# Performance work log

Hardware: AMD Instinct MI355X
Metric: run time of the kernel (lower is better)

Reference implementation:

```python
import math
import jax
import jax.numpy as jnp
from jax import lax
import numpy as np

D_MODEL = 1024
BATCH = 4
SEQ = 8192
DEPTH = 2

GRID_W = 64
HEAD_DIM = 64
N_BRANCH = 4
BRANCH_W = 256
Q_BLOCK = 128
ROPE_THETA = 10000.0
EPS = 1e-6
NEG_INF = -1e30

MLA_HEADS = 4
MLA_Q_LORA = 256
MLA_KV_LORA = 128
MLA_NOPE = 64
MLA_ROPE = 32
MLA_V = 64

GQA_HEADS = 4
GQA_KV_HEADS = 2

DIL_PATTERNS = ((128, 1), (512, 4), (2048, 16))
DIL_GROUPS = 3
DIL_HEADS = 4

WIN_HEADS = 4
WIN_KV_HEADS = 2
WIN_HALF = 128
WIN_BLOCK = 128

T5_BUCKETS = 32
T5_MAX_DIST = 1024
T5_HEADS = DIL_GROUPS * DIL_HEADS + WIN_HEADS

IN_WIDTHS = (
    MLA_Q_LORA, MLA_KV_LORA, MLA_ROPE,
    GQA_HEADS * HEAD_DIM, GQA_KV_HEADS * HEAD_DIM, GQA_KV_HEADS * HEAD_DIM,
    DIL_GROUPS * DIL_HEADS * HEAD_DIM, DIL_GROUPS * DIL_HEADS * HEAD_DIM, DIL_GROUPS * DIL_HEADS * HEAD_DIM,
    WIN_HEADS * HEAD_DIM, WIN_KV_HEADS * HEAD_DIM, WIN_KV_HEADS * HEAD_DIM,
    N_BRANCH * BRANCH_W,
    N_BRANCH * D_MODEL,
)
IN_WIDTH = sum(IN_WIDTHS)


def rms_norm(x, g):
    xf = x.astype(jnp.float32)
    y = xf * lax.rsqrt(jnp.mean(xf * xf, axis=-1, keepdims=True) + EPS)
    return (y * g.astype(jnp.float32)).astype(x.dtype)


def rope_angles(pos, dim):
    inv = ROPE_THETA ** (-jnp.arange(0, dim, 2, dtype=jnp.float32) / dim)
    return pos.astype(jnp.float32)[:, None] * inv[None, :]


def apply_rope(x, ang):
    half = x.shape[-1] // 2
    xf = x.astype(jnp.float32)
    cos = jnp.cos(ang)[None, :, None, :]
    sin = jnp.sin(ang)[None, :, None, :]
    x1, x2 = xf[..., :half], xf[..., half:]
    return jnp.concatenate([x1 * cos - x2 * sin, x1 * sin + x2 * cos], axis=-1).astype(x.dtype)


def axial_rope(x, ang_row, ang_col):
    half = x.shape[-1] // 2
    return jnp.concatenate([apply_rope(x[..., :half], ang_row), apply_rope(x[..., half:], ang_col)], axis=-1)


def t5_bucket(rel):
    nb = T5_BUCKETS // 2
    max_exact = nb // 2
    n = jnp.abs(rel)
    nf = jnp.maximum(n, 1).astype(jnp.float32)
    large = max_exact + (jnp.log(nf / max_exact) / math.log(T5_MAX_DIST / max_exact)
                         * (nb - max_exact)).astype(jnp.int32)
    large = jnp.minimum(large, nb - 1)
    return jnp.where(rel > 0, nb, 0) + jnp.where(n < max_exact, n, large)


def band_t5_bias(table, block, stride, head_lo, hk, g):
    offs = jnp.arange(3 * block)[None, :] - block - jnp.arange(block)[:, None]
    bias = table[t5_bucket(offs * stride)][..., head_lo:head_lo + hk * g]
    return jnp.transpose(bias, (2, 0, 1)).reshape(hk, g, block, 3 * block).astype(jnp.float32)


def dense_attention(q, k, v):
    b, s, hk, g, d = q.shape
    scale = d ** -0.5
    nblk = s // Q_BLOCK
    qb = jnp.moveaxis(q.reshape(b, nblk, Q_BLOCK, hk, g, d), 1, 0)

    def attend(q_blk):
        logits = jnp.einsum("bqkgd,bskd->bkgqs", q_blk, k).astype(jnp.float32) * scale
        p = jax.nn.softmax(logits, axis=-1).astype(v.dtype)
        return jnp.einsum("bkgqs,bskd->bqkgd", p, v)

    out = lax.map(attend, qb)
    return jnp.moveaxis(out, 0, 1).reshape(b, s, hk, g, v.shape[-1])


def banded_attention(q, k, v, half_window, block, bias, sink):
    b, L, hk, g, d = q.shape
    dv = v.shape[-1]
    scale = d ** -0.5
    nblk = -(-L // block)
    lp = nblk * block
    pad = lp - L
    qp = jnp.pad(q, ((0, 0), (0, pad), (0, 0), (0, 0), (0, 0)))
    kp = jnp.pad(k, ((0, 0), (block, block + pad), (0, 0), (0, 0)))
    vp = jnp.pad(v, ((0, 0), (block, block + pad), (0, 0), (0, 0)))
    valid = jnp.pad(jnp.ones((L,), dtype=bool), (block, block + pad)).reshape(nblk + 2, block)
    kb = kp.reshape(b, nblk + 2, block, hk, d)
    vb = vp.reshape(b, nblk + 2, block, hk, dv)
    kband = jnp.concatenate([kb[:, :-2], kb[:, 1:-1], kb[:, 2:]], axis=2)
    vband = jnp.concatenate([vb[:, :-2], vb[:, 1:-1], vb[:, 2:]], axis=2)
    kvalid = jnp.concatenate([valid[:-2], valid[1:-1], valid[2:]], axis=1)
    offs = jnp.arange(3 * block)[None, :] - block - jnp.arange(block)[:, None]
    mask = (jnp.abs(offs) <= half_window)[None, :, :] & kvalid[:, None, :]
    qb = qp.reshape(b, nblk, block, hk, g, d)
    logits = jnp.einsum("bnqkgd,bnskd->bnkgqs", qb, kband).astype(jnp.float32) * scale + bias
    logits = jnp.where(mask[None, :, None, None], logits, NEG_INF)
    m = jnp.max(logits, axis=-1, keepdims=True)
    if sink is not None:
        sk = sink.astype(jnp.float32)[None, None, :, :, None, None]
        m = jnp.maximum(m, sk)
        e = jnp.exp(logits - m)
        ssum = jnp.sum(e, axis=-1, keepdims=True) + jnp.exp(sk - m)
    else:
        e = jnp.exp(logits - m)
        ssum = jnp.sum(e, axis=-1, keepdims=True)
    p = (e / ssum).astype(v.dtype)
    out = jnp.einsum("bnkgqs,bnskd->bnqkgd", p, vband).reshape(b, lp, hk, g, dv)[:, :L]
    lse = (m + jnp.log(ssum))[..., 0]
    lse = jnp.transpose(lse, (0, 1, 4, 2, 3)).reshape(b, lp, hk, g)[:, :L]
    return out, lse


def dilated_group(q, k, v, dilation, half_steps, bias):
    b, s, h, d = q.shape
    L = s // dilation

    def to_sub(t):
        return t.reshape(b, L, dilation, h, d).transpose(0, 2, 1, 3, 4).reshape(b * dilation, L, h, d)

    out, lse = banded_attention(to_sub(q)[:, :, :, None, :], to_sub(k), to_sub(v),
                                half_steps, half_steps, bias, None)
    out = out[:, :, :, 0].reshape(b, dilation, L, h, d).transpose(0, 2, 1, 3, 4).reshape(b, s, h, d)
    lse = lse[..., 0].reshape(b, dilation, L, h).transpose(0, 2, 1, 3).reshape(b, s, h)
    return out, lse


def setup_inputs(seed: int = 0) -> dict:
    key = jax.random.key(seed)
    ks = jax.random.split(key, 16)
    f32 = jnp.float32

    def nrm(k, shape, scale):
        return jax.random.normal(k, shape, f32) * scale

    def gain(k, shape):
        return 1.0 + 0.05 * jax.random.normal(k, shape, f32)

    return {
        "x": nrm(ks[0], (BATCH, SEQ, D_MODEL), 1.0),
        "norm_g": gain(ks[1], (DEPTH, D_MODEL)),
        "w_in": nrm(ks[2], (DEPTH, D_MODEL, IN_WIDTH), D_MODEL ** -0.5),
        "mla_q_norm_g": gain(ks[3], (DEPTH, MLA_Q_LORA)),
        "mla_kv_norm_g": gain(ks[4], (DEPTH, MLA_KV_LORA)),
        "w_mla_q_up": nrm(ks[5], (DEPTH, MLA_Q_LORA, MLA_HEADS * (MLA_NOPE + MLA_ROPE)), MLA_Q_LORA ** -0.5),
        "w_mla_kv_up": nrm(ks[6], (DEPTH, MLA_KV_LORA, MLA_HEADS * (MLA_NOPE + MLA_V)), MLA_KV_LORA ** -0.5),
        "gqa_q_norm_g": gain(ks[7], (DEPTH, HEAD_DIM)),
        "gqa_k_norm_g": gain(ks[8], (DEPTH, HEAD_DIM)),
        "win_sink": nrm(ks[9], (DEPTH, WIN_HEADS), 0.5),
        "t5_table": nrm(ks[10], (T5_BUCKETS, T5_HEADS), 0.2),
        "w_branch": nrm(ks[11], (DEPTH, N_BRANCH, BRANCH_W, D_MODEL), BRANCH_W ** -0.5),
        "w_out": nrm(ks[12], (DEPTH, D_MODEL, D_MODEL), D_MODEL ** -0.5),
        "final_norm_g": gain(ks[13], (D_MODEL,)),
    }


def reference(x, norm_g, w_in, mla_q_norm_g, mla_kv_norm_g, w_mla_q_up, w_mla_kv_up,
              gqa_q_norm_g, gqa_k_norm_g, win_sink, t5_table, w_branch, w_out, final_norm_g):
    b, s, _ = x.shape
    rows = s // GRID_W
    pos = jnp.arange(s, dtype=jnp.int32)
    row_idx = jnp.repeat(jnp.arange(rows, dtype=jnp.int32), GRID_W)
    col_idx = jnp.tile(jnp.arange(GRID_W, dtype=jnp.int32), rows)
    ang_1d = rope_angles(pos, MLA_ROPE)
    ang_row = rope_angles(row_idx, HEAD_DIM // 2)
    ang_col = rope_angles(col_idx, HEAD_DIM // 2)

    dil_bias = [band_t5_bias(t5_table, w // (2 * r), r, gi * DIL_HEADS, DIL_HEADS, 1)
                for gi, (w, r) in enumerate(DIL_PATTERNS)]
    g_win = WIN_HEADS // WIN_KV_HEADS
    win_bias = band_t5_bias(t5_table, WIN_BLOCK, 1, DIL_GROUPS * DIL_HEADS, WIN_KV_HEADS, g_win)
    split_at = np.cumsum(IN_WIDTHS)[:-1].tolist()
    g_gqa = GQA_HEADS // GQA_KV_HEADS

    for l in range(DEPTH):
        xn = rms_norm(x, norm_g[l])
        proj = xn @ w_in[l]
        (a_q, a_kv, a_kr, b_q, b_k, b_v, c_q, c_k, c_v,
         d_q, d_k, d_v, gate_path, merge_logits) = jnp.split(proj, split_at, axis=-1)

        cq = rms_norm(a_q, mla_q_norm_g[l])
        qa = (cq @ w_mla_q_up[l]).reshape(b, s, MLA_HEADS, MLA_NOPE + MLA_ROPE)
        q_a = jnp.concatenate([qa[..., :MLA_NOPE], apply_rope(qa[..., MLA_NOPE:], ang_1d)], axis=-1)
        ckv = rms_norm(a_kv, mla_kv_norm_g[l])
        kv = (ckv @ w_mla_kv_up[l]).reshape(b, s, MLA_HEADS, MLA_NOPE + MLA_V)
        k_rope = apply_rope(a_kr[:, :, None, :], ang_1d)
        k_a = jnp.concatenate([kv[..., :MLA_NOPE],
                               jnp.broadcast_to(k_rope, (b, s, MLA_HEADS, MLA_ROPE))], axis=-1)
        y_a = dense_attention(q_a[:, :, :, None, :], k_a, kv[..., MLA_NOPE:]).reshape(b, s, MLA_HEADS * MLA_V)

        q_b = axial_rope(rms_norm(b_q.reshape(b, s, GQA_HEADS, HEAD_DIM), gqa_q_norm_g[l]), ang_row, ang_col)
        k_b = axial_rope(rms_norm(b_k.reshape(b, s, GQA_KV_HEADS, HEAD_DIM), gqa_k_norm_g[l]), ang_row, ang_col)
        y_b = dense_attention(q_b.reshape(b, s, GQA_KV_HEADS, g_gqa, HEAD_DIM), k_b,
                              b_v.reshape(b, s, GQA_KV_HEADS, HEAD_DIM)).reshape(b, s, GQA_HEADS * HEAD_DIM)

        cq5 = c_q.reshape(b, s, DIL_GROUPS, DIL_HEADS, HEAD_DIM)
        ck5 = c_k.reshape(b, s, DIL_GROUPS, DIL_HEADS, HEAD_DIM)
        cv5 = c_v.reshape(b, s, DIL_GROUPS, DIL_HEADS, HEAD_DIM)
        outs, lses = [], []
        for gi, (w, r) in enumerate(DIL_PATTERNS):
            o, lse = dilated_group(cq5[:, :, gi], ck5[:, :, gi], cv5[:, :, gi], r, w // (2 * r), dil_bias[gi])
            outs.append(o)
            lses.append(lse)
        alpha = jax.nn.softmax(jnp.stack(lses, axis=0), axis=0)
        y_c = jnp.sum(alpha[..., None] * jnp.stack(outs, axis=0).astype(jnp.float32), axis=0)
        y_c = y_c.astype(x.dtype).reshape(b, s, DIL_HEADS * HEAD_DIM)

        y_d, _ = banded_attention(d_q.reshape(b, s, WIN_KV_HEADS, g_win, HEAD_DIM),
                                  d_k.reshape(b, s, WIN_KV_HEADS, HEAD_DIM),
                                  d_v.reshape(b, s, WIN_KV_HEADS, HEAD_DIM),
                                  WIN_HALF, WIN_BLOCK, win_bias,
                                  win_sink[l].reshape(WIN_KV_HEADS, g_win))
        y_d = y_d.reshape(b, s, WIN_HEADS * HEAD_DIM)

        y = jnp.concatenate([y_a, y_b, y_c, y_d], axis=-1) * jax.nn.silu(gate_path)
        branch = jnp.einsum("bsnc,ncd->bsnd", y.reshape(b, s, N_BRANCH, BRANCH_W), w_branch[l])
        gates = jax.nn.sigmoid(merge_logits.reshape(b, s, N_BRANCH, D_MODEL))
        x = x + jnp.sum(gates * branch, axis=2) @ w_out[l]

    return rms_norm(x, final_norm_g)
```

## Files before the change

kernel.hip:

```cpp
#include <hip/hip_runtime.h>
#include <hip/hip_cooperative_groups.h>
#include <cstdio>
namespace cg = cooperative_groups;

typedef unsigned short bf16_t;
using bf16x8 = __attribute__((ext_vector_type(8))) short;
using f32x4 = __attribute__((ext_vector_type(4))) float;
using u32x4 = __attribute__((ext_vector_type(4))) unsigned;
using f32x16 = __attribute__((ext_vector_type(16))) float;
using bf16x4 = __attribute__((ext_vector_type(4))) short;
#define DI __device__ __forceinline__

constexpr int SEQ = 8192;
constexpr int PW = 4864;
constexpr int C_BQ = 0, C_BK = 256, C_BV = 384, C_CQ = 512, C_CK = 1280, C_CV = 2048, C_DQ = 2816, C_DK = 3072,
              C_DV = 3200, C_GATE = 3328, C_AQ = 4352, C_AKV = 4608, C_AKR = 4736;
constexpr int C_MERGED = 512;

struct Params {
  const float* x; const float* norm_g; const float* w_in; const float* q_norm_g; const float* kv_norm_g;
  const float* w_q_up; const float* w_kv_up; const float* gq_g; const float* gk_g; const float* sink;
  const float* t5; const float* w_branch; const float* w_out; const float* final_g;
  float* out; char* ws;
};
// ... 137 lines not shown
    float4 v[4]; float ss = 0.f;
#pragma unroll
    for (int j = 0; j < 4; ++j) { v[j] = s[lane + 64 * j]; ss += v[j].x * v[j].x + v[j].y * v[j].y + v[j].z * v[j].z + v[j].w * v[j].w; }
    ss = wave_sum(ss);
    float sc = rsqrtf(ss * (1.0f / 1024.0f) + 1e-6f);
#pragma unroll
    for (int j = 0; j < 4; ++j) {
      float4 gg = ((const float4*)g)[lane + 64 * j];
      uint2 o; o.x = pack2(v[j].x * sc * gg.x, v[j].y * sc * gg.y); o.y = pack2(v[j].z * sc * gg.z, v[j].w * sc * gg.w);
      *(uint2*)(dst + row * 1024 + (lane + 64 * j) * 4) = o;
    }
  }
}
DI void norm_rows_f32(float* io, const float* __restrict__ g, int item) {
  const int lane = otid() & 63, wid = otid() >> 6;
  for (int i = 0; i < 8; ++i) {
    size_t row = (size_t)item * 32 + wid * 8 + i;
    float4* s = (float4*)(io + row * 1024);
    float4 v[4]; float ss = 0.f;
#pragma unroll
    for (int j = 0; j < 4; ++j) { v[j] = s[lane + 64 * j]; ss += v[j].x * v[j].x + v[j].y * v[j].y + v[j].z * v[j].z + v[j].w * v[j].w; }
    ss = wave_sum(ss);
    float sc = rsqrtf(ss * (1.0f / 1024.0f) + 1e-6f);
#pragma unroll
    for (int j = 0; j < 4; ++j) {
      float4 gg = ((const float4*)g)[lane + 64 * j];
      float4 o; o.x = v[j].x * sc * gg.x; o.y = v[j].y * sc * gg.y; o.z = v[j].z * sc * gg.z; o.w = v[j].w * sc * gg.w;
      s[lane + 64 * j] = o;
    }
  }
}

constexpr int LLD = 72;
constexpr int GST = 128 * LLD;
template <int NT>
DI void gemm_mainloop(f32x4 (&acc)[4][NT], const bf16_t* A, int lda, const bf16_t* Bt, int ldb, int K, bf16_t* sA, bf16_t* sB) {
  constexpr int NB = NT;
  const int tid = otid(), lane = tid & 63, wid = tid >> 6;
  const int wm = wid >> 1, wn = wid & 1, fr = lane & 15, fq = lane >> 4;
  u32x4 ra[4], rb[NB];
  const int nk = K >> 6;
  const bf16_t* ap = A + (size_t)(tid >> 3) * lda + (tid & 7) * 8;
  const bf16_t* bp = Bt + (size_t)(tid >> 3) * ldb + (tid & 7) * 8;
  const int so = (tid >> 3) * LLD + (tid & 7) * 8;
#define GLOAD(ko) do { \
    _Pragma("unroll") for (int i = 0; i < 4; ++i) ra[i] = *(const u32x4*)(ap + (size_t)(32 * i) * lda + (ko)); \
    _Pragma("unroll") for (int i = 0; i < NB; ++i) rb[i] = *(const u32x4*)(bp + (size_t)(32 * i) * ldb + (ko)); } while (0)
#define GSTORE(st) do { \
    _Pragma("unroll") for (int i = 0; i < 4; ++i) *(u32x4*)(sA + (st) * GST + so + 32 * i * LLD) = ra[i]; \
    _Pragma("unroll") for (int i = 0; i < NB; ++i) *(u32x4*)(sB + (st) * GST + so + 32 * i * LLD) = rb[i]; } while (0)
  __syncthreads();
  GLOAD(0); GSTORE(0);
  if (nk > 1) GLOAD(64);
  __syncthreads();
  for (int kt = 0; kt < nk; ++kt) {
    const int cur = kt & 1;
    if (kt + 1 < nk) { GSTORE(cur ^ 1); if (kt + 2 < nk) GLOAD((kt + 2) * 64); }
    const bf16_t* cA = sA + cur * GST; const bf16_t* cB = sB + cur * GST;
#pragma unroll
    for (int ks = 0; ks < 2; ++ks) {
      bf16x8 af[4], bfr[NT];
#pragma unroll
      for (int mi = 0; mi < 4; ++mi) af[mi] = *(const bf16x8*)(cA + (wm * 64 + mi * 16 + fr) * LLD + ks * 32 + fq * 8);
#pragma unroll
      for (int ni = 0; ni < NT; ++ni) bfr[ni] = *(const bf16x8*)(cB + (wn * NT * 16 + ni * 16 + fr) * LLD + ks * 32 + fq * 8);
#pragma unroll
      for (int mi = 0; mi < 4; ++mi)
#pragma unroll
        for (int ni = 0; ni < NT; ++ni) acc[mi][ni] = __builtin_amdgcn_mfma_f32_16x16x32_bf16(bfr[ni], af[mi], acc[mi][ni], 0, 0, 0);
    }
    __syncthreads();
  }
#undef GLOAD
#undef GSTORE
}
template <int NT>
DI void zero_acc(f32x4 (&acc)[4][NT]) {
#pragma unroll
  for (int mi = 0; mi < 4; ++mi)
#pragma unroll
    for (int ni = 0; ni < NT; ++ni) acc[mi][ni] = f32x4{0.f, 0.f, 0.f, 0.f};
}

DI void inproj_tile(const Params& p, int l, int tile, char* smem) {
  bf16_t* sA = (bf16_t*)smem; bf16_t* sB = sA + 2 * GST;
  const int mt = tile & 255, nt = tile >> 8;
  f32x4 acc[4][4]; zero_acc<4>(acc);
  gemm_mainloop<4>(acc, P_XN + (size_t)mt * 128 * 1024, 1024, P_W1T + ((size_t)l * 4864 + nt * 128) * 1024, 1024, 1024, sA, sB);
  const int lane = otid() & 63, wid = otid() >> 6, wm = wid >> 1, wn = wid & 1, fr = lane & 15, fq = lane >> 4;
#pragma unroll
  for (int mi = 0; mi < 4; ++mi)
#pragma unroll
    for (int ni = 0; ni < 4; ++ni) {
      size_t row = (size_t)mt * 128 + wm * 64 + mi * 16 + fr; int col = nt * 128 + wn * 64 + ni * 16 + fq * 4;
      uint2 o; o.x = pack2(acc[mi][ni][0], acc[mi][ni][1]); o.y = pack2(acc[mi][ni][2], acc[mi][ni][3]);
      *(uint2*)(P_PROJ + row * PW + col) = o;
    }
}

DI void row_scales(const bf16_t* A, int lda, int K, float* sRow) {
  const int row = otid() >> 1, half = otid() & 1;
  const int per = K >> 1;
  const bf16_t* a = A + (size_t)row * lda + half * per;
  float ss = 0.f;
  for (int c = 0; c < per; c += 8) {
    uint4 u = *(const uint4*)(a + c);
    float f;
// ... 99 lines not shown
  bf16x4 r; asm volatile("ds_read_b64_tr_b16 %0, %1 offset:%2" : "=&v"(r) : "v"(addr), "i"(OFF) : "memory"); return r;
}
DI float half_swap_max(float v) {
  auto rr = __builtin_amdgcn_permlane32_swap(__float_as_uint(v), __float_as_uint(v), false, false);
  return fmaxf(__uint_as_float(rr[0]), __uint_as_float(rr[1]));
}
DI float half_swap_sum(float v) {
  auto rr = __builtin_amdgcn_permlane32_swap(__float_as_uint(v), __float_as_uint(v), false, false);
  return __uint_as_float(rr[0]) + __uint_as_float(rr[1]);
}
DI bf16x8 pack8(const f32x16& p, int base) {
  u32x4 w = {pack2(p[base + 0], p[base + 1]), pack2(p[base + 2], p[base + 3]), pack2(p[base + 4], p[base + 5]), pack2(p[base + 6], p[base + 7])};
  return __builtin_bit_cast(bf16x8, w);
}
template <int DB, int VLD> DI void pv_block(f32x16& o, unsigned vb, bf16x8 pb0, bf16x8 pb1, bf16x8 pb2, bf16x8 pb3) {
  constexpr int RB = VLD * 2;
  bf16x4 l0 = tr_read<0 * RB + 64 * DB>(vb), h0 = tr_read<8 * RB + 64 * DB>(vb);
  bf16x4 l1 = tr_read<16 * RB + 64 * DB>(vb), h1 = tr_read<24 * RB + 64 * DB>(vb);
  bf16x4 l2 = tr_read<32 * RB + 64 * DB>(vb), h2 = tr_read<40 * RB + 64 * DB>(vb);
  bf16x4 l3 = tr_read<48 * RB + 64 * DB>(vb), h3 = tr_read<56 * RB + 64 * DB>(vb);
  asm volatile("s_waitcnt lgkmcnt(0)" ::: "memory"); __builtin_amdgcn_sched_barrier(0);
  o = MFMA32(__builtin_shufflevector(l0, h0, 0, 1, 2, 3, 4, 5, 6, 7), pb0, o);
  o = MFMA32(__builtin_shufflevector(l1, h1, 0, 1, 2, 3, 4, 5, 6, 7), pb1, o);
  o = MFMA32(__builtin_shufflevector(l2, h2, 0, 1, 2, 3, 4, 5, 6, 7), pb2, o);
  o = MFMA32(__builtin_shufflevector(l3, h3, 0, 1, 2, 3, 4, 5, 6, 7), pb3, o);
}
DI f32x16 splat16(float v) { f32x16 r;
#pragma unroll
  for (int i = 0; i < 16; ++i) r[i] = v;
  return r; }

template <int DQK>
DI void attn_dense_mfma(const bf16_t* Qb, int ldq, const bf16_t* Kb, int ldk, const bf16_t* Vb, int ldv, bf16_t* gate_io, char* smem, bool store) {
  constexpr int NS = DQK / 16, KLD = DQK + 8, VLD = 72, CPR = DQK / 8, NKC = (64 * CPR) / 256;
  constexpr int KBYTES = 64 * KLD * 2, VBYTES = 64 * VLD * 2;
  char* sKc = smem; char* sVc = smem + 2 * KBYTES;
  const int tid = otid(), lane = tid & 63, wid = tid >> 6, r = lane & 31, h = lane >> 5;
  bf16x8 qf[NS];
#pragma unroll
  for (int s = 0; s < NS; ++s) qf[s] = *(const bf16x8*)(Qb + (size_t)(wid * 32 + r) * ldq + 16 * s + 8 * h);
  int krow[NKC], kcc[NKC];
#pragma unroll
  for (int i = 0; i < NKC; ++i) { int c = tid + 256 * i; krow[i] = c / CPR; kcc[i] = c % CPR; }
  const int vrow0 = tid >> 3, vcc = tid & 7;
  u32x4 rk[NKC], rv[2];
#define DLOAD(k0) do { \
    _Pragma("unroll") for (int i = 0; i < NKC; ++i) rk[i] = *(const u32x4*)(Kb + (size_t)((k0) + krow[i]) * ldk + kcc[i] * 8); \
    rv[0] = *(const u32x4*)(Vb + (size_t)((k0) + vrow0) * ldv + vcc * 8); \
    rv[1] = *(const u32x4*)(Vb + (size_t)((k0) + vrow0 + 32) * ldv + vcc * 8); } while (0)
#define DSTORE(st) do { \
    _Pragma("unroll") for (int i = 0; i < NKC; ++i) *(u32x4*)(sKc + (st) * KBYTES + (krow[i] * KLD + kcc[i] * 8) * 2) = rk[i]; \
    *(u32x4*)(sVc + (st) * VBYTES + (vrow0 * VLD + vcc * 8) * 2) = rv[0]; \
    *(u32x4*)(sVc + (st) * VBYTES + ((vrow0 + 32) * VLD + vcc * 8) * 2) = rv[1]; } while (0)
  const unsigned vb0 = (unsigned)(size_t)sVc + (unsigned)(((4 * h + ((lane & 15) >> 2)) * VLD + 16 * ((lane >> 4) & 1) + 4 * (lane & 3)) * 2);
  f32x16 o0 = splat16(0.f), o1 = splat16(0.f);
  float m_run = 0.f, l_run = 0.f;
  __syncthreads();
  DLOAD(0); DSTORE(0);
  __syncthreads();
  constexpr int NT = SEQ / 64;
  for (int j = 0; j < NT; ++j) {
    const int cur = j & 1;
    if (j + 1 < NT) DLOAD((j + 1) * 64);
    const bf16_t* sK = (const bf16_t*)(sKc + cur * KBYTES);
    f32x16 p0 = splat16(0.f), p1 = splat16(0.f);
#pragma unroll
    for (int s = 0; s < NS; ++s) {
      bf16x8 k0 = *(const bf16x8*)(sK + r * KLD + 16 * s + 8 * h);
      bf16x8 k1 = *(const bf16x8*)(sK + (32 + r) * KLD + 16 * s + 8 * h);
      p0 = MFMA32(k0, qf[s], p0);
      p1 = MFMA32(k1, qf[s], p1);
    }
    float pm = fmaxf(p0[0], p1[0]);
#pragma unroll
    for (int i = 1; i < 16; ++i) pm = fmaxf(pm, fmaxf(p0[i], p1[i]));
    pm = half_swap_max(pm) - m_run;
    if (j == 0 || __any(pm > 8.0f)) {
      float delta;
      if (j == 0) delta = pm;
      else {
        delta = fmaxf(pm, 0.f);
        float alpha = __builtin_amdgcn_exp2f(-delta);
        l_run *= alpha;
#pragma unroll
        for (int i = 0; i < 16; ++i) { o0[i] *= alpha; o1[i] *= alpha; }
      }
      m_run += delta;
    }
    float ls = 0.f;
#pragma unroll
    for (int i = 0; i < 16; ++i) { p0[i] = __builtin_amdgcn_exp2f(p0[i] - m_run); p1[i] = __builtin_amdgcn_exp2f(p1[i] - m_run); ls += p0[i] + p1[i]; }
    l_run += ls;
    bf16x8 pb0 = pack8(p0, 0), pb1 = pack8(p0, 8), pb2 = pack8(p1, 0), pb3 = pack8(p1, 8);
    const unsigned vb = vb0 + cur * VBYTES;
    pv_block<0, VLD>(o0, vb, pb0, pb1, pb2, pb3);
    pv_block<1, VLD>(o1, vb, pb0, pb1, pb2, pb3);
    if (j + 1 < NT) DSTORE(cur ^ 1);
    __syncthreads();
  }
#undef DLOAD
#undef DSTORE
  if (!store) return;
  const float inv = 1.0f / half_swap_sum(l_run);
  bf16_t* grow = gate_io + (size_t)(wid * 32 + r) * PW;
#pragma unroll
  for (int db = 0; db < 2; ++db)
#pragma unroll
    for (int g4 = 0; g4 < 4; ++g4) {
      bf16_t* gp = grow + 32 * db + 8 * g4 + 4 * h;
      uint2 u = *(const uint2*)gp;
      float g[4] = {BLO(u.x), BHI(u.x), BLO(u.y), BHI(u.y)};
      float y[4];
#pragma unroll
      for (int e = 0; e < 4; ++e) { float ov = db == 0 ? o0[4 * g4 + e] : o1[4 * g4 + e]; y[e] = ov * inv * g[e] / (1.0f + __expf(-g[e])); }
      uint2 w; w.x = pack2(y[0], y[1]); w.y = pack2(y[2], y[3]);
      *(uint2*)gp = w;
    }
}
DI void dense_item(const Params& p, int combo, int qblk, char* smem, bool store) {
  const int br = combo >> 4, bh = combo & 15, b = bh >> 2, h = bh & 3;
  const size_t t0 = (size_t)b * SEQ + qblk * 128;
  bf16_t* gate_io = P_PROJ + t0 * PW + C_GATE + br * 256 + h * 64;
  if (br == 0)
    attn_dense_mfma<96>(P_QA + t0 * 384 + h * 96, 384, P_KA + (size_t)b * SEQ * 384 + h * 96, 384, P_VA + (size_t)b * SEQ * 256 + h * 64, 256, gate_io, smem, store);
  else
    attn_dense_mfma<64>(P_PROJ + t0 * PW + C_BQ + h * 64, PW, P_PROJ + (size_t)b * SEQ * PW + C_BK + (h >> 1) * 64, PW,
                        P_PROJ + (size_t)b * SEQ * PW + C_BV + (h >> 1) * 64, PW, gate_io, smem, store);
}

template <int W, bool SINK>
DI void attn_band_mfma(const bf16_t* Qb, size_t ldq, const bf16_t* Kb, const bf16_t* Vb, size_t ldk, int L, int i0,
                       const float* lut_g, float sink2, bf16_t* outp, size_t ldo, float* lse_out, size_t ldl, char* smem) {
  constexpr int NS = 4, KLD = 72, VLD = 72, NTW = (128 + 2 * W) / 64, LUTN = 2 * W + 1;
  constexpr int KBYTES = 64 * KLD * 2, VBYTES = 64 * VLD * 2;
  char* sKc = smem; char* sVc = smem + 2 * KBYTES; float* sLut = (float*)(smem + 2 * KBYTES + 2 * VBYTES);
  const int tid = otid(), lane = tid & 63, wid = tid >> 6, r = lane & 31, h = lane >> 5;
  __syncthreads();
  for (int e = tid; e < LUTN; e += 256) sLut[e] = lut_g[e];
  const int qi = i0 + wid * 32 + r;
  bf16x8 qf[NS];
#pragma unroll
  for (int s = 0; s < NS; ++s) qf[s] = *(const bf16x8*)(Qb + (size_t)qi * ldq + 16 * s + 8 * h);
  const int srow = tid >> 3, scc = tid & 7;
  u32x4 rk[2], rv[2];
#define BLOAD(k0) do { \
    rk[0] = *(const u32x4*)(Kb + (size_t)((k0) + srow) * ldk + scc * 8); rk[1] = *(const u32x4*)(Kb + (size_t)((k0) + srow + 32) * ldk + scc * 8); \
    rv[0] = *(const u32x4*)(Vb + (size_t)((k0) + srow) * ldk + scc * 8); rv[1] = *(const u32x4*)(Vb + (size_t)((k0) + srow + 32) * ldk + scc * 8); } while (0)
#define BSTORE(st) do { \
    *(u32x4*)(sKc + (st) * KBYTES + (srow * KLD + scc * 8) * 2) = rk[0]; *(u32x4*)(sKc + (st) * KBYTES + ((srow + 32) * KLD + scc * 8) * 2) = rk[1]; \
    *(u32x4*)(sVc + (st) * VBYTES + (srow * VLD + scc * 8) * 2) = rv[0]; *(u32x4*)(sVc + (st) * VBYTES + ((srow + 32) * VLD + scc * 8) * 2) = rv[1]; } while (0)
  const unsigned vb0 = (unsigned)(size_t)sVc + (unsigned)(((4 * h + ((lane & 15) >> 2)) * VLD + 16 * ((lane >> 4) & 1) + 4 * (lane & 3)) * 2);
  f32x16 o0 = splat16(0.f), o1 = splat16(0.f);
  float m_run = SINK ? sink2 : 0.f, l_run = (SINK && h == 0) ? 1.f : 0.f;
  bool seen = SINK;
  f32x16 negm = splat16(-m_run);
  const int lo = (i0 == 0) ? W / 64 : 0, hi = (i0 + 128 >= L) ? NTW - W / 64 : NTW;
  BLOAD(i0 - W + 64 * lo); BSTORE(0);
  __syncthreads();
  for (int j = lo; j < hi; ++j) {
    const int cur = (j - lo) & 1, k0 = i0 - W + 64 * j;
    if (j + 1 < hi) BLOAD(k0 + 64);
    const bf16_t* sK = (const bf16_t*)(sKc + cur * KBYTES);
    f32x16 p0 = negm, p1 = negm;
#pragma unroll
    for (int s = 0; s < NS; ++s) {
      bf16x8 k0f = *(const bf16x8*)(sK + r * KLD + 16 * s + 8 * h);
// ... 76 lines not shown
                              P_LUTD + hq * 257, p.sink[l * 4 + hq] * LOG2E, base + C_GATE + 768 + hq * 64, PW, nullptr, 0, smem);
  }
}
DI void combine_c(const Params& p) {
  for (size_t u = (size_t)blockIdx.x * 256 + otid(); u < (size_t)32768 * 32; u += (size_t)gridDim.x * 256) {
    const size_t t = u >> 5; const int h = (int)(u >> 3) & 3, ch = (int)u & 7;
    const float* ls = P_LSE + t * 12 + h;
    float l0 = ls[0], l1 = ls[4], l2 = ls[8];
    float mx = fmaxf(l0, fmaxf(l1, l2));
    float a0 = __builtin_amdgcn_exp2f(l0 - mx), a1 = __builtin_amdgcn_exp2f(l1 - mx), a2 = __builtin_amdgcn_exp2f(l2 - mx);
    float inv = 1.0f / (a0 + a1 + a2); a0 *= inv; a1 *= inv; a2 *= inv;
    const bf16_t* row = P_PROJ + t * PW;
    uint4 x0 = *(const uint4*)(row + C_CQ + h * 64 + ch * 8), x1 = *(const uint4*)(row + C_CQ + 256 + h * 64 + ch * 8),
          x2 = *(const uint4*)(row + C_CQ + 512 + h * 64 + ch * 8);
    bf16_t* gp = P_PROJ + t * PW + C_GATE + 512 + h * 64 + ch * 8;
    uint4 gu = *(const uint4*)gp;
    unsigned xa[4] = {x0.x, x0.y, x0.z, x0.w}, xb[4] = {x1.x, x1.y, x1.z, x1.w}, xc[4] = {x2.x, x2.y, x2.z, x2.w}, gg[4] = {gu.x, gu.y, gu.z, gu.w};
    unsigned ov[4];
#pragma unroll
    for (int e = 0; e < 4; ++e) {
      float ylo = a0 * BLO(xa[e]) + a1 * BLO(xb[e]) + a2 * BLO(xc[e]);
      float yhi = a0 * BHI(xa[e]) + a1 * BHI(xb[e]) + a2 * BHI(xc[e]);
      float glo = BLO(gg[e]), ghi = BHI(gg[e]);
      ov[e] = pack2(ylo * glo / (1.0f + __expf(-glo)), yhi * ghi / (1.0f + __expf(-ghi)));
    }
    uint4 w; w.x = ov[0]; w.y = ov[1]; w.z = ov[2]; w.w = ov[3];
    *(uint4*)gp = w;
  }
}

DI void merge_tile(const Params& p, int l, int tile, char* smem) {
  bf16_t* sA = (bf16_t*)smem; bf16_t* sB = sA + 2 * GST;
  const int mt = tile & 255, nt = tile >> 8;
  f32x4 accM[4][2]; zero_acc<2>(accM);
  for (int n = 0; n < 4; ++n) {
    f32x4 accG[4][2]; zero_acc<2>(accG);
    gemm_mainloop<2>(accG, P_XN + (size_t)mt * 128 * 1024, 1024, P_WMT + ((size_t)l * 4096 + n * 1024 + nt * 64) * 1024, 1024, 1024, sA, sB);
    f32x4 accB[4][2]; zero_acc<2>(accB);
    gemm_mainloop<2>(accB, P_PROJ + (size_t)mt * 128 * PW + C_GATE + n * 256, PW, P_WBT + ((size_t)(l * 4 + n) * 1024 + nt * 64) * 256, 256, 256, sA, sB);
#pragma unroll
    for (int mi = 0; mi < 4; ++mi)
#pragma unroll
      for (int ni = 0; ni < 2; ++ni)
#pragma unroll
        for (int j = 0; j < 4; ++j) accM[mi][ni][j] += accB[mi][ni][j] / (1.0f + __expf(-accG[mi][ni][j]));
  }
  const int lane = otid() & 63, wid = otid() >> 6, wm = wid >> 1, wn = wid & 1, fr = lane & 15, fq = lane >> 4;
#pragma unroll
  for (int mi = 0; mi < 4; ++mi)
#pragma unroll
    for (int ni = 0; ni < 2; ++ni) {
      size_t row = (size_t)mt * 128 + wm * 64 + mi * 16 + fr; int col = nt * 64 + wn * 32 + ni * 16 + fq * 4;
      uint2 o; o.x = pack2(accM[mi][ni][0], accM[mi][ni][1]); o.y = pack2(accM[mi][ni][2], accM[mi][ni][3]);
      *(uint2*)(P_PROJ + row * PW + C_MERGED + col) = o;
    }
}

DI void outproj_tile(const Params& p, int l, int tile, char* smem) {
  bf16_t* sA = (bf16_t*)smem; bf16_t* sB = sA + 2 * GST;
  const int mt = tile & 255, nt = tile >> 8;
  f32x4 acc[4][4]; zero_acc<4>(acc);
  gemm_mainloop<4>(acc, P_PROJ + (size_t)mt * 128 * PW + C_MERGED, PW, P_WOT + ((size_t)l * 1024 + nt * 128) * 1024, 1024, 1024, sA, sB);
  const float* xin = l == 0 ? p.x : p.out;
  const int lane = otid() & 63, wid = otid() >> 6, wm = wid >> 1, wn = wid & 1, fr = lane & 15, fq = lane >> 4;
#pragma unroll
  for (int mi = 0; mi < 4; ++mi)
#pragma unroll
    for (int ni = 0; ni < 4; ++ni) {
      size_t row = (size_t)mt * 128 + wm * 64 + mi * 16 + fr; int col = nt * 128 + wn * 64 + ni * 16 + fq * 4;
      float4 xi = *(const float4*)(xin + row * 1024 + col);
      float4 o; o.x = xi.x + acc[mi][ni][0]; o.y = xi.y + acc[mi][ni][1]; o.z = xi.z + acc[mi][ni][2]; o.w = xi.w + acc[mi][ni][3];
      *(float4*)(p.out + row * 1024 + col) = o;
    }
}


#define XB_TMO      128
#define XB_XCNT(j)  (256  + 64 * (j))
#define XB_XSUB(j)  (1280 + 64 * (j))
#define XB_XGEN(j)  (2304 + 64 * (j))
#define XB_TOP      3328
#define XB_TOPGEN   3392
#define XCD_BAR_WORDS 3456
#define XB_SPIN_CAP (1u << 18)
#define LAS __attribute__((address_space(3)))
// ... 49 lines not shown
  }
  __syncthreads();
}

DI void run_phase(const Params& p, int ph, char* smem, bool never) {
  const int G = gridDim.x, B = blockIdx.x;
  if (ph == 0) {
    for (int i = B; i < 6097; i += G) prep_item(p, i, (float*)smem);
    for (int i = B; i < 1024; i += G) norm_rows_bf16(p.x, p.norm_g, P_XN, i);
  } else if (ph == 14) {
    for (int i = B; i < 1024; i += G) norm_rows_f32(p.out, p.final_g, i);
  } else if (ph == 7) {
    for (int i = B; i < 1024; i += G) norm_rows_bf16(p.out, p.norm_g + 1024, P_XN, i);
  } else {
    const int l = ph > 7 ? 1 : 0; const int s = ph > 7 ? ph - 8 : ph - 1;
    const int xcd = B & 7, lb = B >> 3, nl = G >> 3;
    if (s == 0) {
      for (int w = lb; w < 64 * 20; w += nl) {
        const int it = w >> 6, l64 = w & 63, a = it / 5, gn = it % 5;
        const int mt = 8 * (xcd + 8 * a) + (l64 & 7), nt = 8 * gn + (l64 >> 3);
        if (nt < 38) inproj_tile(p, l, nt * 256 + mt, smem);
      }
    }
    else if (s == 1) { for (int i = B; i < 2048; i += G) mla_item(p, l, i, smem); }
    else if (s == 2) {
#ifdef REP_DENSE
      for (int w = lb; w < 256; w += nl) dense_item(p, xcd + 8 * (w >> 6), w & 63, smem, never);
#endif
      for (int w = lb; w < 256; w += nl) dense_item(p, xcd + 8 * (w >> 6), w & 63, smem, true);
      for (int i = B; i < 4096; i += G) band_item(p, l, i, smem);
    }
    else if (s == 3) { combine_c(p); }
    else if (s == 4) {
      for (int w = lb; w < 64 * 8; w += nl) {
        const int it = w >> 6, l64 = w & 63, a = it >> 1, gn = it & 1;
        const int mt = 8 * (xcd + 8 * a) + (l64 & 7), nt = 8 * gn + (l64 >> 3);
        merge_tile(p, l, nt * 256 + mt, smem);
      }
    }
    else {
      for (int w = lb; w < 64 * 4; w += nl) {
        const int a = w >> 6, l64 = w & 63;
        const int mt = 8 * (xcd + 8 * a) + (l64 & 7), nt = l64 >> 3;
        outproj_tile(p, l, nt * 256 + mt, smem);
      }
    }
  }
}

__global__ void __launch_bounds__(256, 2) mega(Params p, int ph_lo, int ph_hi) {
  __shared__ __attribute__((aligned(16))) char smem[74240];
  __shared__ uint4 xb_words;
  cg::grid_group grid = cg::this_grid();
  if (threadIdx.x == 0) xb_words = make_uint4(0u, 0u, 0u, 0u);
  __syncthreads();
  XcdBarrier xb = xcd_barrier_post((unsigned*)(p.ws + OFF_BAR), (volatile LAS unsigned*)&xb_words);
  if (ph_hi == 12345) grid.sync();
  for (int ph = ph_lo; ph < ph_hi; ++ph) {
    run_phase(p, ph, smem, ph_hi == 12345);
    if (ph + 1 < ph_hi) xcd_barrier(xb);
  }
}

extern "C" void kernel_launch(void* const* d_in, const int* in_sizes, int n_in, void* d_out, int out_size, void* d_ws,
                              size_t ws_size, hipStream_t stream) {
  Params p{};
  p.x = (const float*)d_in[0]; p.norm_g = (const float*)d_in[1]; p.w_in = (const float*)d_in[2];
  p.q_norm_g = (const float*)d_in[3]; p.kv_norm_g = (const float*)d_in[4]; p.w_q_up = (const float*)d_in[5];
  p.w_kv_up = (const float*)d_in[6]; p.gq_g = (const float*)d_in[7]; p.gk_g = (const float*)d_in[8];
  p.sink = (const float*)d_in[9]; p.t5 = (const float*)d_in[10]; p.w_branch = (const float*)d_in[11];
  p.w_out = (const float*)d_in[12]; p.final_g = (const float*)d_in[13];
  p.out = (float*)d_out;
  p.ws = (char*)d_ws;
  if (WS_NEED > ws_size) { fprintf(stderr, "workspace too small: need %zu have %zu\n", (size_t)WS_NEED, ws_size); return; }

  static int grid_blocks = 0;
  if (!grid_blocks) {
    int dev = 0, cus = 0, per_cu = 0;
    hipGetDevice(&dev);
    hipDeviceGetAttribute(&cus, hipDeviceAttributeMultiprocessorCount, dev);
    hipOccupancyMaxActiveBlocksPerMultiprocessor(&per_cu, mega, 256, 0);
    if (per_cu < 1) per_cu = 1;
    if (per_cu > 2) per_cu = 2;
    grid_blocks = cus * per_cu;
// ... 8 lines not shown
```

Measured before the change: 5.428 ms.

## Swizzle GEMM LDS, software-pipeline dense attention QK, widen merge tiles

The GEMM shared-memory tiles drop row padding in favour of an XOR swizzle, which shrinks the LDS footprint. The dense attention loop is restructured so the QK^T for the next tile is issued while softmax and PV of the current tile run, with two-tile unrolling and split K/V loads; V padding grows to 96. The merge phase now uses 128-wide output tiles with sigmoid gates packed to bf16 and reused across two half-width branch GEMMs, halving the number of gate-GEMM passes over the normalised input. Together these aim to cut LDS bank conflicts, expose MFMA/softmax overlap, and reduce redundant A-operand loads, at the cost of more registers and bf16 rounding of gates.

```diff
diff --git a/kernel.hip b/kernel.hip
--- a/kernel.hip
+++ b/kernel.hip
@@ -193,9 +193,9 @@
 }
 
 constexpr int LLD = 72;
-constexpr int GST = 128 * LLD;
-template <int NT>
-DI void gemm_mainloop(f32x4 (&acc)[4][NT], const bf16_t* A, int lda, const bf16_t* Bt, int ldb, int K, bf16_t* sA, bf16_t* sB) {
+constexpr int GST = 128 * 64;
+template <int NT, bool LOWREG = false>
+DI void gemm_mainloop(f32x4 (&acc)[4][NT], const bf16_t* A, int lda, const bf16_t* Bt, int ldb, int K, bf16_t* sA, bf16_t* sB, int bstride = 32) {
   constexpr int NB = NT;
   const int tid = otid(), lane = tid & 63, wid = tid >> 6;
   const int wm = wid >> 1, wn = wid & 1, fr = lane & 15, fq = lane >> 4;
@@ -203,13 +203,23 @@
   const int nk = K >> 6;
   const bf16_t* ap = A + (size_t)(tid >> 3) * lda + (tid & 7) * 8;
   const bf16_t* bp = Bt + (size_t)(tid >> 3) * ldb + (tid & 7) * 8;
-  const int so = (tid >> 3) * LLD + (tid & 7) * 8;
+  const int so = (tid >> 3) * 64 + (((tid & 7) ^ ((tid >> 4) & 7)) * 8);
+  const int fsw = fr >> 1;
 #define GLOAD(ko) do { \
     _Pragma("unroll") for (int i = 0; i < 4; ++i) ra[i] = *(const u32x4*)(ap + (size_t)(32 * i) * lda + (ko)); \
-    _Pragma("unroll") for (int i = 0; i < NB; ++i) rb[i] = *(const u32x4*)(bp + (size_t)(32 * i) * ldb + (ko)); } while (0)
+    _Pragma("unroll") for (int i = 0; i < NB; ++i) rb[i] = *(const u32x4*)(bp + (size_t)(bstride * i) * ldb + (ko)); } while (0)
 #define GSTORE(st) do { \
-    _Pragma("unroll") for (int i = 0; i < 4; ++i) *(u32x4*)(sA + (st) * GST + so + 32 * i * LLD) = ra[i]; \
-    _Pragma("unroll") for (int i = 0; i < NB; ++i) *(u32x4*)(sB + (st) * GST + so + 32 * i * LLD) = rb[i]; } while (0)
+    _Pragma("unroll") for (int i = 0; i < 4; ++i) *(u32x4*)(sA + (st) * GST + so + 32 * i * 64) = ra[i]; \
+    _Pragma("unroll") for (int i = 0; i < NB; ++i) *(u32x4*)(sB + (st) * GST + so + 32 * i * 64) = rb[i]; } while (0)
+#define GCOMPUTE(st) do { \
+    const bf16_t* cA = sA + (st) * GST; const bf16_t* cB = sB + (st) * GST; \
+    _Pragma("unroll") for (int ks = 0; ks < 2; ++ks) { \
+      bf16x8 af[4], bfr[NT]; \
+      _Pragma("unroll") for (int mi = 0; mi < 4; ++mi) af[mi] = *(const bf16x8*)(cA + (wm * 64 + mi * 16 + fr) * 64 + (((ks * 4 + fq) ^ fsw) * 8)); \
+      _Pragma("unroll") for (int ni = 0; ni < NT; ++ni) bfr[ni] = *(const bf16x8*)(cB + (wn * NT * 16 + ni * 16 + fr) * 64 + (((ks * 4 + fq) ^ fsw) * 8)); \
+      _Pragma("unroll") for (int mi = 0; mi < 4; ++mi) \
+        _Pragma("unroll") for (int ni = 0; ni < NT; ++ni) acc[mi][ni] = __builtin_amdgcn_mfma_f32_16x16x32_bf16(bfr[ni], af[mi], acc[mi][ni], 0, 0, 0); \
+    } } while (0)
   __syncthreads();
   GLOAD(0); GSTORE(0);
   if (nk > 1) GLOAD(64);
@@ -217,23 +227,26 @@
   for (int kt = 0; kt < nk; ++kt) {
     const int cur = kt & 1;
     if (kt + 1 < nk) { GSTORE(cur ^ 1); if (kt + 2 < nk) GLOAD((kt + 2) * 64); }
-    const bf16_t* cA = sA + cur * GST; const bf16_t* cB = sB + cur * GST;
-#pragma unroll
-    for (int ks = 0; ks < 2; ++ks) {
-      bf16x8 af[4], bfr[NT];
-#pragma unroll
-      for (int mi = 0; mi < 4; ++mi) af[mi] = *(const bf16x8*)(cA + (wm * 64 + mi * 16 + fr) * LLD + ks * 32 + fq * 8);
-#pragma unroll
-      for (int ni = 0; ni < NT; ++ni) bfr[ni] = *(const bf16x8*)(cB + (wn * NT * 16 + ni * 16 + fr) * LLD + ks * 32 + fq * 8);
-#pragma unroll
-      for (int mi = 0; mi < 4; ++mi)
-#pragma unroll
-        for (int ni = 0; ni < NT; ++ni) acc[mi][ni] = __builtin_amdgcn_mfma_f32_16x16x32_bf16(bfr[ni], af[mi], acc[mi][ni], 0, 0, 0);
-    }
+    if (LOWREG) {
+      const bf16_t* cA = sA + cur * GST; const bf16_t* cB = sB + cur * GST;
+#pragma nounroll
+      for (int ks = 0; ks < 2; ++ks) {
+        bf16x8 af[4], bfr[NT];
+#pragma unroll
+        for (int mi = 0; mi < 4; ++mi) af[mi] = *(const bf16x8*)(cA + (wm * 64 + mi * 16 + fr) * 64 + (((ks * 4 + fq) ^ fsw) * 8));
+#pragma unroll
+        for (int ni = 0; ni < NT; ++ni) bfr[ni] = *(const bf16x8*)(cB + (wn * NT * 16 + ni * 16 + fr) * 64 + (((ks * 4 + fq) ^ fsw) * 8));
+#pragma unroll
+        for (int mi = 0; mi < 4; ++mi)
+#pragma unroll
+          for (int ni = 0; ni < NT; ++ni) acc[mi][ni] = __builtin_amdgcn_mfma_f32_16x16x32_bf16(bfr[ni], af[mi], acc[mi][ni], 0, 0, 0);
+      }
+    } else GCOMPUTE(cur);
     __syncthreads();
   }
 #undef GLOAD
 #undef GSTORE
+#undef GCOMPUTE
 }
 template <int NT>
 DI void zero_acc(f32x4 (&acc)[4][NT]) {
@@ -399,74 +412,82 @@
 
 template <int DQK>
 DI void attn_dense_mfma(const bf16_t* Qb, int ldq, const bf16_t* Kb, int ldk, const bf16_t* Vb, int ldv, bf16_t* gate_io, char* smem, bool store) {
-  constexpr int NS = DQK / 16, KLD = DQK + 8, VLD = 72, CPR = DQK / 8, NKC = (64 * CPR) / 256;
+  constexpr int NS = DQK / 16, KLD = DQK + 8, VLD = 96, CPR = DQK / 8, NKC = (64 * CPR) / 256;
   constexpr int KBYTES = 64 * KLD * 2, VBYTES = 64 * VLD * 2;
   char* sKc = smem; char* sVc = smem + 2 * KBYTES;
   const int tid = otid(), lane = tid & 63, wid = tid >> 6, r = lane & 31, h = lane >> 5;
   bf16x8 qf[NS];
 #pragma unroll
   for (int s = 0; s < NS; ++s) qf[s] = *(const bf16x8*)(Qb + (size_t)(wid * 32 + r) * ldq + 16 * s + 8 * h);
-  int krow[NKC], kcc[NKC];
-#pragma unroll
-  for (int i = 0; i < NKC; ++i) { int c = tid + 256 * i; krow[i] = c / CPR; kcc[i] = c % CPR; }
-  const int vrow0 = tid >> 3, vcc = tid & 7;
+  const bf16_t* kp = Kb + (size_t)(tid >> 2) * ldk + (tid & 3) * (NKC * 8);
+  const int kso = ((tid >> 2) * KLD + (tid & 3) * (NKC * 8)) * 2;
+  const bf16_t* vp0 = Vb + (size_t)(tid >> 3) * ldv + (tid & 7) * 8;
+  const bf16_t* vp1 = vp0 + (size_t)32 * ldv;
+  const int vso = ((tid >> 3) * VLD + (tid & 7) * 8) * 2;
+  const size_t kstep = (size_t)64 * ldk, vstep = (size_t)64 * ldv;
   u32x4 rk[NKC], rv[2];
-#define DLOAD(k0) do { \
-    _Pragma("unroll") for (int i = 0; i < NKC; ++i) rk[i] = *(const u32x4*)(Kb + (size_t)((k0) + krow[i]) * ldk + kcc[i] * 8); \
-    rv[0] = *(const u32x4*)(Vb + (size_t)((k0) + vrow0) * ldv + vcc * 8); \
-    rv[1] = *(const u32x4*)(Vb + (size_t)((k0) + vrow0 + 32) * ldv + vcc * 8); } while (0)
-#define DSTORE(st) do { \
-    _Pragma("unroll") for (int i = 0; i < NKC; ++i) *(u32x4*)(sKc + (st) * KBYTES + (krow[i] * KLD + kcc[i] * 8) * 2) = rk[i]; \
-    *(u32x4*)(sVc + (st) * VBYTES + (vrow0 * VLD + vcc * 8) * 2) = rv[0]; \
-    *(u32x4*)(sVc + (st) * VBYTES + ((vrow0 + 32) * VLD + vcc * 8) * 2) = rv[1]; } while (0)
+#define KLOAD() do { _Pragma("unroll") for (int i = 0; i < NKC; ++i) rk[i] = *(const u32x4*)(kp + i * 8); kp += kstep; } while (0)
+#define VLOAD() do { rv[0] = *(const u32x4*)vp0; rv[1] = *(const u32x4*)vp1; vp0 += vstep; vp1 += vstep; } while (0)
+#define KSTORE(st) do { _Pragma("unroll") for (int i = 0; i < NKC; ++i) *(u32x4*)(sKc + (st) * KBYTES + kso + i * 16) = rk[i]; } while (0)
+#define VSTORE(st) do { *(u32x4*)(sVc + (st) * VBYTES + vso) = rv[0]; *(u32x4*)(sVc + (st) * VBYTES + vso + 32 * VLD * 2) = rv[1]; } while (0)
+#define QKT(P0, P1, st) do { \
+    const bf16_t* sK = (const bf16_t*)(sKc + (st) * KBYTES) + r * KLD + 8 * h; \
+    P0 = negm; P1 = negm; \
+    _Pragma("unroll") for (int s = 0; s < NS; ++s) { \
+      bf16x8 k0 = *(const bf16x8*)(sK + 16 * s); bf16x8 k1 = *(const bf16x8*)(sK + 32 * KLD + 16 * s); \
+      P0 = MFMA32(k0, qf[s], P0); P1 = MFMA32(k1, qf[s], P1); } } while (0)
   const unsigned vb0 = (unsigned)(size_t)sVc + (unsigned)(((4 * h + ((lane & 15) >> 2)) * VLD + 16 * ((lane >> 4) & 1) + 4 * (lane & 3)) * 2);
-  f32x16 o0 = splat16(0.f), o1 = splat16(0.f);
+  f32x16 o0 = splat16(0.f), o1 = splat16(0.f), negm = splat16(0.f);
+  f32x16 pa0, pa1, pc0, pc1;
   float m_run = 0.f, l_run = 0.f;
-  __syncthreads();
-  DLOAD(0); DSTORE(0);
-  __syncthreads();
   constexpr int NT = SEQ / 64;
-  for (int j = 0; j < NT; ++j) {
-    const int cur = j & 1;
-    if (j + 1 < NT) DLOAD((j + 1) * 64);
-    const bf16_t* sK = (const bf16_t*)(sKc + cur * KBYTES);
-    f32x16 p0 = splat16(0.f), p1 = splat16(0.f);
-#pragma unroll
-    for (int s = 0; s < NS; ++s) {
-      bf16x8 k0 = *(const bf16x8*)(sK + r * KLD + 16 * s + 8 * h);
-      bf16x8 k1 = *(const bf16x8*)(sK + (32 + r) * KLD + 16 * s + 8 * h);
-      p0 = MFMA32(k0, qf[s], p0);
-      p1 = MFMA32(k1, qf[s], p1);
-    }
-    float pm = fmaxf(p0[0], p1[0]);
-#pragma unroll
-    for (int i = 1; i < 16; ++i) pm = fmaxf(pm, fmaxf(p0[i], p1[i]));
-    pm = half_swap_max(pm) - m_run;
-    if (j == 0 || __any(pm > 8.0f)) {
-      float delta;
-      if (j == 0) delta = pm;
-      else {
-        delta = fmaxf(pm, 0.f);
-        float alpha = __builtin_amdgcn_exp2f(-delta);
-        l_run *= alpha;
-#pragma unroll
-        for (int i = 0; i < 16; ++i) { o0[i] *= alpha; o1[i] *= alpha; }
-      }
-      m_run += delta;
-    }
-    float ls = 0.f;
-#pragma unroll
-    for (int i = 0; i < 16; ++i) { p0[i] = __builtin_amdgcn_exp2f(p0[i] - m_run); p1[i] = __builtin_amdgcn_exp2f(p1[i] - m_run); ls += p0[i] + p1[i]; }
-    l_run += ls;
-    bf16x8 pb0 = pack8(p0, 0), pb1 = pack8(p0, 8), pb2 = pack8(p1, 0), pb3 = pack8(p1, 8);
-    const unsigned vb = vb0 + cur * VBYTES;
-    pv_block<0, VLD>(o0, vb, pb0, pb1, pb2, pb3);
-    pv_block<1, VLD>(o1, vb, pb0, pb1, pb2, pb3);
-    if (j + 1 < NT) DSTORE(cur ^ 1);
-    __syncthreads();
-  }
-#undef DLOAD
-#undef DSTORE
+  __syncthreads();
+  KLOAD(); VLOAD(); KSTORE(0); VSTORE(0);
+  KLOAD(); KSTORE(1);
+  __syncthreads();
+  QKT(pa0, pa1, 0);
+  __syncthreads();
+#define STEP(SC0, SC1, SN0, SN1, PAR, FIRST, LK, LV) do { \
+    if (LK) KLOAD(); \
+    if (LV) VLOAD(); \
+    float pm = fmaxf(SC0[0], SC1[0]); \
+    _Pragma("unroll") for (int i = 1; i < 16; i += 1) pm = fmaxf(fmaxf(pm, SC0[i]), SC1[i]); \
+    pm = half_swap_max(pm); \
+    if ((FIRST) || __any(pm > 8.0f)) { \
+      float delta; \
+      if (FIRST) delta = pm; \
+      else { delta = fmaxf(pm, 0.f); float alpha = __builtin_amdgcn_exp2f(-delta); l_run *= alpha; \
+        _Pragma("unroll") for (int i = 0; i < 16; ++i) { o0[i] *= alpha; o1[i] *= alpha; } } \
+      m_run += delta; \
+      _Pragma("unroll") for (int i = 0; i < 16; ++i) { SC0[i] -= delta; SC1[i] -= delta; } \
+      negm = splat16(-m_run); \
+    } \
+    if (LV) QKT(SN0, SN1, (PAR) ^ 1); \
+    float ls = 0.f; \
+    _Pragma("unroll") for (int i = 0; i < 16; ++i) { SC0[i] = __builtin_amdgcn_exp2f(SC0[i]); SC1[i] = __builtin_amdgcn_exp2f(SC1[i]); ls += SC0[i] + SC1[i]; } \
+    l_run += ls; \
+    bf16x8 pb0 = pack8(SC0, 0), pb1 = pack8(SC0, 8), pb2 = pack8(SC1, 0), pb3 = pack8(SC1, 8); \
+    const unsigned vb = vb0 + (PAR) * VBYTES; \
+    pv_block<0, VLD>(o0, vb, pb0, pb1, pb2, pb3); \
+    pv_block<1, VLD>(o1, vb, pb0, pb1, pb2, pb3); \
+    if (LK) KSTORE(PAR); \
+    if (LV) VSTORE((PAR) ^ 1); \
+    __syncthreads(); } while (0)
+  pc0 = negm; pc1 = negm;
+  STEP(pa0, pa1, pc0, pc1, 0, true, 1, 1);
+  STEP(pc0, pc1, pa0, pa1, 1, false, 1, 1);
+  for (int j = 2; j < NT - 2; j += 2) {
+    STEP(pa0, pa1, pc0, pc1, 0, false, 1, 1);
+    STEP(pc0, pc1, pa0, pa1, 1, false, 1, 1);
+  }
+  STEP(pa0, pa1, pc0, pc1, 0, false, 0, 1);
+  STEP(pc0, pc1, pa0, pa1, 1, false, 0, 0);
+#undef STEP
+#undef QKT
+#undef KLOAD
+#undef VLOAD
+#undef KSTORE
+#undef VSTORE
   if (!store) return;
   const float inv = 1.0f / half_swap_sum(l_run);
   bf16_t* grow = gate_io + (size_t)(wid * 32 + r) * PW;
@@ -498,7 +519,7 @@
 template <int W, bool SINK>
 DI void attn_band_mfma(const bf16_t* Qb, size_t ldq, const bf16_t* Kb, const bf16_t* Vb, size_t ldk, int L, int i0,
                        const float* lut_g, float sink2, bf16_t* outp, size_t ldo, float* lse_out, size_t ldl, char* smem) {
-  constexpr int NS = 4, KLD = 72, VLD = 72, NTW = (128 + 2 * W) / 64, LUTN = 2 * W + 1;
+  constexpr int NS = 4, KLD = 72, VLD = 96, NTW = (128 + 2 * W) / 64, LUTN = 2 * W + 1;
   constexpr int KBYTES = 64 * KLD * 2, VBYTES = 64 * VLD * 2;
   char* sKc = smem; char* sVc = smem + 2 * KBYTES; float* sLut = (float*)(smem + 2 * KBYTES + 2 * VBYTES);
   const int tid = otid(), lane = tid & 63, wid = tid >> 6, r = lane & 31, h = lane >> 5;
@@ -641,25 +662,43 @@
 DI void merge_tile(const Params& p, int l, int tile, char* smem) {
   bf16_t* sA = (bf16_t*)smem; bf16_t* sB = sA + 2 * GST;
   const int mt = tile & 255, nt = tile >> 8;
-  f32x4 accM[4][2]; zero_acc<2>(accM);
+  f32x4 accM[4][4]; zero_acc<4>(accM);
+#pragma unroll 1
   for (int n = 0; n < 4; ++n) {
-    f32x4 accG[4][2]; zero_acc<2>(accG);
-    gemm_mainloop<2>(accG, P_XN + (size_t)mt * 128 * 1024, 1024, P_WMT + ((size_t)l * 4096 + n * 1024 + nt * 64) * 1024, 1024, 1024, sA, sB);
-    f32x4 accB[4][2]; zero_acc<2>(accB);
-    gemm_mainloop<2>(accB, P_PROJ + (size_t)mt * 128 * PW + C_GATE + n * 256, PW, P_WBT + ((size_t)(l * 4 + n) * 1024 + nt * 64) * 256, 256, 256, sA, sB);
-#pragma unroll
-    for (int mi = 0; mi < 4; ++mi)
-#pragma unroll
-      for (int ni = 0; ni < 2; ++ni)
-#pragma unroll
-        for (int j = 0; j < 4; ++j) accM[mi][ni][j] += accB[mi][ni][j] / (1.0f + __expf(-accG[mi][ni][j]));
+    unsigned sg[4][4][2];
+    {
+      f32x4 accG[4][4]; zero_acc<4>(accG);
+      gemm_mainloop<4>(accG, P_XN + (size_t)mt * 128 * 1024, 1024, P_WMT + ((size_t)l * 4096 + n * 1024 + nt * 128) * 1024, 1024, 1024, sA, sB);
+#pragma unroll
+      for (int mi = 0; mi < 4; ++mi)
+#pragma unroll
+        for (int ni = 0; ni < 4; ++ni) {
+          float s0 = 1.0f / (1.0f + __expf(-accG[mi][ni][0])), s1 = 1.0f / (1.0f + __expf(-accG[mi][ni][1]));
+          float s2 = 1.0f / (1.0f + __expf(-accG[mi][ni][2])), s3 = 1.0f / (1.0f + __expf(-accG[mi][ni][3]));
+          sg[mi][ni][0] = pack2(s0, s1); sg[mi][ni][1] = pack2(s2, s3);
+        }
+    }
+#pragma unroll
+    for (int half = 0; half < 2; ++half) {
+      f32x4 accB[4][2]; zero_acc<2>(accB);
+      gemm_mainloop<2>(accB, P_PROJ + (size_t)mt * 128 * PW + C_GATE + n * 256, PW,
+                       P_WBT + ((size_t)(l * 4 + n) * 1024 + nt * 128 + half * 32) * 256, 256, 256, sA, sB, 64);
+#pragma unroll
+      for (int mi = 0; mi < 4; ++mi)
+#pragma unroll
+        for (int ni = 0; ni < 2; ++ni) {
+          const int nn = half * 2 + ni;
+          accM[mi][nn][0] += accB[mi][ni][0] * BLO(sg[mi][nn][0]); accM[mi][nn][1] += accB[mi][ni][1] * BHI(sg[mi][nn][0]);
+          accM[mi][nn][2] += accB[mi][ni][2] * BLO(sg[mi][nn][1]); accM[mi][nn][3] += accB[mi][ni][3] * BHI(sg[mi][nn][1]);
+        }
+    }
   }
   const int lane = otid() & 63, wid = otid() >> 6, wm = wid >> 1, wn = wid & 1, fr = lane & 15, fq = lane >> 4;
 #pragma unroll
   for (int mi = 0; mi < 4; ++mi)
 #pragma unroll
-    for (int ni = 0; ni < 2; ++ni) {
-      size_t row = (size_t)mt * 128 + wm * 64 + mi * 16 + fr; int col = nt * 64 + wn * 32 + ni * 16 + fq * 4;
+    for (int ni = 0; ni < 4; ++ni) {
+      size_t row = (size_t)mt * 128 + wm * 64 + mi * 16 + fr; int col = nt * 128 + wn * 64 + ni * 16 + fq * 4;
       uint2 o; o.x = pack2(accM[mi][ni][0], accM[mi][ni][1]); o.y = pack2(accM[mi][ni][2], accM[mi][ni][3]);
       *(uint2*)(P_PROJ + row * PW + C_MERGED + col) = o;
     }
@@ -775,9 +814,9 @@
     }
     else if (s == 3) { combine_c(p); }
     else if (s == 4) {
-      for (int w = lb; w < 64 * 8; w += nl) {
-        const int it = w >> 6, l64 = w & 63, a = it >> 1, gn = it & 1;
-        const int mt = 8 * (xcd + 8 * a) + (l64 & 7), nt = 8 * gn + (l64 >> 3);
+      for (int w = lb; w < 64 * 4; w += nl) {
+        const int a = w >> 6, l64 = w & 63;
+        const int mt = 8 * (xcd + 8 * a) + (l64 & 7), nt = l64 >> 3;
         merge_tile(p, l, nt * 256 + mt, smem);
       }
     }
@@ -792,7 +831,7 @@
 }
 
 __global__ void __launch_bounds__(256, 2) mega(Params p, int ph_lo, int ph_hi) {
-  __shared__ __attribute__((aligned(16))) char smem[74240];
+  __shared__ __attribute__((aligned(16))) char smem[66048];
   __shared__ uint4 xb_words;
   cg::grid_group grid = cg::this_grid();
   if (threadIdx.x == 0) xb_words = make_uint4(0u, 0u, 0u, 0u);
```

Measured after the change: 4.992 ms. 1.09x faster.
